# Performance work log

Hardware: AMD Instinct MI355X
Metric: run time of the kernel (lower is better)

The kernel has to match this reference:

```python
import jax, jax.numpy as jnp
from jax import lax
import numpy as np

D_MODEL = 4096
BATCH = 4
SEQ = 2048
DEPTH = 1
DEC_BATCH = 32
DEC_SEQ = 1
PAST_LEN = 8192

HEAD_DIM = 128
N_GROUPS_A = 3
HEADS_PER_GROUP = 8
N_HEADS_A = N_GROUPS_A * HEADS_PER_GROUP
WINDOWS = (128, 512, 2048)
DILATIONS = (1, 4, 16)
QBLOCK = 128
A_OUT = HEADS_PER_GROUP * HEAD_DIM
QKV_WIDTH = 3 * N_HEADS_A * HEAD_DIM
POOL_WINDOWS = (2, 4, 8, 16)
N_POOL_GROUPS = len(POOL_WINDOWS)
POOL_WIDTH = D_MODEL // 2
POOL_GROUP_WIDTH = POOL_WIDTH // N_POOL_GROUPS
POOL_OUT_GROUP = D_MODEL // N_POOL_GROUPS
POOL_HIST = max(POOL_WINDOWS) - 1
IN_WIDTH = QKV_WIDTH + POOL_WIDTH + 2 * D_MODEL
D_FF = -((-8 * D_MODEL) // (3 * 256)) * 256
RMS_EPS = 1e-6
ALIBI_MAX_EXP = 8.0


def rms_norm(x, g):
    xf = x.astype(jnp.float32)
    y = xf * lax.rsqrt(jnp.mean(xf * xf, axis=-1, keepdims=True) + RMS_EPS)
    return (y * g.astype(jnp.float32)).astype(x.dtype)


def alibi_slopes():
    s = np.array([2.0 ** (-ALIBI_MAX_EXP * (i + 1) / N_HEADS_A) for i in range(N_HEADS_A)], dtype=np.float32)
    return jnp.asarray(s.reshape(N_GROUPS_A, HEADS_PER_GROUP))


def project_inputs(h, w_in):
    b, t, _ = h.shape
    z = jnp.einsum('btd,de->bte', h, w_in)
    qkv = z[..., :QKV_WIDTH].reshape(b, t, 3, N_GROUPS_A, HEADS_PER_GROUP, HEAD_DIM)
    u = z[..., QKV_WIDTH:QKV_WIDTH + POOL_WIDTH]
    gates = z[..., QKV_WIDTH + POOL_WIDTH:].reshape(b, t, 2, D_MODEL)
    return qkv[:, :, 0], qkv[:, :, 1], qkv[:, :, 2], u, gates


def dilated_band_attention(q, k, v, dil, band, slopes):
    b, s_len, h, dh = q.shape
    n_sub = s_len // dil
    n_blk = -(-n_sub // QBLOCK)
    l_pad = n_blk * QBLOCK

    def to_sub(a):
        a = a.reshape(b, n_sub, dil, h, dh).transpose(0, 2, 1, 3, 4)
        return jnp.pad(a, ((0, 0), (0, 0), (0, l_pad - n_sub), (0, 0), (0, 0)))

    def windows(a):
        a = jnp.pad(a, ((0, 0), (0, 0), (QBLOCK, 0), (0, 0), (0, 0)))
        a = a.reshape(b, dil, n_blk + 1, QBLOCK, h, dh)
        return jnp.concatenate([a[:, :, :-1], a[:, :, 1:]], axis=3)

    qb = to_sub(q).reshape(b, dil, n_blk, QBLOCK, h, dh)
    kw = windows(to_sub(k))
    vw = windows(to_sub(v))
    scores = jnp.einsum('brnqhd,brnkhd->brnhqk', qb, kw,
                        preferred_element_type=jnp.float32) * (HEAD_DIM ** -0.5)
    q_idx = jnp.arange(QBLOCK)
    k_idx = jnp.arange(2 * QBLOCK) - QBLOCK
    delta = q_idx[:, None] - k_idx[None, :]
    k_sub = (jnp.arange(n_blk) * QBLOCK)[:, None, None] + k_idx[None, None, :]
    valid = (delta >= 0) & (delta <= band) & (k_sub >= 0)
    bias = -slopes[:, None, None] * (dil * delta).astype(jnp.float32)[None]
    scores = jnp.where(valid[None, None, :, None], scores + bias[None, None, None], -jnp.inf)
    m = jnp.max(scores, axis=-1)
    p = jnp.exp(scores - m[..., None])
    den = jnp.sum(p, axis=-1)
    num = jnp.einsum('brnhqk,brnkhd->brnqhd', p, vw.astype(jnp.float32))

    def from_sub(a):
        a = a.reshape((b, dil, l_pad) + a.shape[4:])[:, :, :n_sub]
        a = jnp.moveaxis(a, 1, 2)
        return a.reshape((b, s_len) + a.shape[3:])

    return from_sub(num), from_sub(jnp.swapaxes(m, 3, 4)), from_sub(jnp.swapaxes(den, 3, 4))


def dilated_cached_attention(q, k_new, v_new, k_buf, v_buf, dil, band, slopes):
    bd, t_new, h, dh = q.shape
    l_buf = k_buf.shape[1]
    kf = jnp.concatenate([k_buf, k_new.astype(k_buf.dtype)], axis=1)
    vf = jnp.concatenate([v_buf, v_new.astype(v_buf.dtype)], axis=1)
    steps = jnp.arange(band + 1)
    idx = l_buf + jnp.arange(t_new)[:, None] - dil * steps[None, :]
    valid = idx >= 0
    flat = jnp.clip(idx, 0).reshape(-1)
    kg = jnp.take(kf, flat, axis=1).reshape(bd, t_new, band + 1, h, dh)
    vg = jnp.take(vf, flat, axis=1).reshape(bd, t_new, band + 1, h, dh)
    scores = jnp.einsum('bthd,btkhd->bthk', q, kg,
                        preferred_element_type=jnp.float32) * (HEAD_DIM ** -0.5)
    scores = scores - (slopes[:, None] * (dil * steps).astype(jnp.float32)[None, :])[None, None]
    scores = jnp.where(valid[None, :, None, :], scores, -jnp.inf)
    m = jnp.max(scores, axis=-1)
    p = jnp.exp(scores - m[..., None])
    den = jnp.sum(p, axis=-1)
    num = jnp.einsum('bthk,btkhd->bthd', p, vg.astype(jnp.float32))
    return num, m, den, kf[:, t_new:], vf[:, t_new:]


def multi_scale_pool(u_hist, u_new, start_pos):
    b, t_new, _ = u_new.shape
    u = jnp.concatenate([u_hist.astype(jnp.float32), u_new.astype(jnp.float32)], axis=1)
    cs = jnp.concatenate([jnp.zeros((b, 1, POOL_WIDTH), jnp.float32), jnp.cumsum(u, axis=1)], axis=1)
    pos = start_pos + jnp.arange(t_new)
    un = u_new.astype(jnp.float32)
    outs = []
    for g, w in enumerate(POOL_WINDOWS):
        sl = slice(g * POOL_GROUP_WIDTH, (g + 1) * POOL_GROUP_WIDTH)
        tot = cs[:, POOL_HIST + 1:, sl] - cs[:, POOL_HIST + 1 - w:POOL_HIST + 1 - w + t_new, sl]
        cnt = jnp.minimum(w, pos + 1).astype(jnp.float32)
        outs.append(tot / cnt[None, :, None] - un[..., sl])
    return jnp.stack(outs, axis=2)


def finish_layer(x, attn_parts, pooled, gates, w_up_attn, w_pool_map, pool_scale, w_out,
                 norm_ffn, w_ffn_gate, w_ffn_up, w_ffn_down):
    b, t, _ = x.shape
    num = jnp.stack([p[0] for p in attn_parts])
    m = jnp.stack([p[1] for p in attn_parts])
    den = jnp.stack([p[2] for p in attn_parts])
    e = jnp.exp(m - jnp.max(m, axis=0, keepdims=True))
    attn = jnp.sum(e[..., None] * num, axis=0) / jnp.sum(e * den, axis=0)[..., None]
    a = jnp.einsum('bte,ed->btd', attn.reshape(b, t, A_OUT).astype(x.dtype), w_up_attn)
    pb = jnp.einsum('btgc,gce->btge', pooled.astype(x.dtype), w_pool_map).reshape(b, t, D_MODEL) * pool_scale
    mix = jax.nn.sigmoid(gates[:, :, 0]) * a + jax.nn.sigmoid(gates[:, :, 1]) * pb
    x = x + jnp.einsum('btd,de->bte', mix, w_out)
    hf = rms_norm(x, norm_ffn)
    ff = jax.nn.silu(jnp.einsum('btd,df->btf', hf, w_ffn_gate)) * jnp.einsum('btd,df->btf', hf, w_ffn_up)
    return x + jnp.einsum('btf,fd->btd', ff, w_ffn_down)


def setup_inputs(seed: int = 0) -> dict:
    key = jax.random.key(seed)
    ks = jax.random.split(key, 20)
    f32 = jnp.float32

    def nrm(k, shape, scale=1.0):
        return jax.random.normal(k, shape, f32) * scale

    def cache_shape(w):
        return (DEPTH, DEC_BATCH, min(w, PAST_LEN), HEADS_PER_GROUP, HEAD_DIM)

    return {
        'x_prompt': nrm(ks[0], (BATCH, SEQ, D_MODEL)),
        'x_sample': nrm(ks[1], (DEC_BATCH, DEC_SEQ, D_MODEL)),
        'cache_k_w128': nrm(ks[2], cache_shape(WINDOWS[0])),
        'cache_v_w128': nrm(ks[3], cache_shape(WINDOWS[0])),
        'cache_k_w512': nrm(ks[4], cache_shape(WINDOWS[1])),
        'cache_v_w512': nrm(ks[5], cache_shape(WINDOWS[1])),
        'cache_k_w2048': nrm(ks[6], cache_shape(WINDOWS[2])),
        'cache_v_w2048': nrm(ks[7], cache_shape(WINDOWS[2])),
        'state_pool': nrm(ks[8], (DEPTH, DEC_BATCH, POOL_HIST, POOL_WIDTH)),
        'norm_mix': 1.0 + nrm(ks[9], (DEPTH, D_MODEL), 0.02),
        'w_in': nrm(ks[10], (DEPTH, D_MODEL, IN_WIDTH), D_MODEL ** -0.5),
        'w_up_attn': nrm(ks[11], (DEPTH, A_OUT, D_MODEL), A_OUT ** -0.5),
        'w_pool_map': nrm(ks[12], (DEPTH, N_POOL_GROUPS, POOL_GROUP_WIDTH, POOL_OUT_GROUP), POOL_GROUP_WIDTH ** -0.5),
        'pool_scale': 1.0 + nrm(ks[13], (DEPTH, D_MODEL), 0.02),
        'w_out': nrm(ks[14], (DEPTH, D_MODEL, D_MODEL), D_MODEL ** -0.5),
        'norm_ffn': 1.0 + nrm(ks[15], (DEPTH, D_MODEL), 0.02),
        'w_ffn_gate': nrm(ks[16], (DEPTH, D_MODEL, D_FF), D_MODEL ** -0.5),
        'w_ffn_up': nrm(ks[17], (DEPTH, D_MODEL, D_FF), D_MODEL ** -0.5),
        'w_ffn_down': nrm(ks[18], (DEPTH, D_FF, D_MODEL), D_FF ** -0.5),
        'norm_final': 1.0 + nrm(ks[19], (D_MODEL,), 0.02),
    }


def reference(x_prompt, x_sample, cache_k_w128, cache_v_w128, cache_k_w512, cache_v_w512,
              cache_k_w2048, cache_v_w2048, state_pool, norm_mix, w_in, w_up_attn, w_pool_map,
              pool_scale, w_out, norm_ffn, w_ffn_gate, w_ffn_up, w_ffn_down, norm_final):
    slopes = alibi_slopes()
    k_caches = (cache_k_w128, cache_k_w512, cache_k_w2048)
    v_caches = (cache_v_w128, cache_v_w512, cache_v_w2048)
    xp, xs = x_prompt, x_sample
    n_prompt, seq_len = x_prompt.shape[0], x_prompt.shape[1]
    kp_out = [[] for _ in WINDOWS]
    vp_out = [[] for _ in WINDOWS]
    ksm_out = [[] for _ in WINDOWS]
    vsm_out = [[] for _ in WINDOWS]
    pool_p_out, pool_s_out = [], []
    for l in range(DEPTH):
        hp = rms_norm(xp, norm_mix[l])
        hs = rms_norm(xs, norm_mix[l])
        qp, kp, vp, up, gp = project_inputs(hp, w_in[l])
        qs, ksm, vsm, us, gs = project_inputs(hs, w_in[l])
        parts_p, parts_s = [], []
        for g in range(N_GROUPS_A):
            dil = DILATIONS[g]
            band = WINDOWS[g] // dil
            parts_p.append(dilated_band_attention(qp[:, :, g], kp[:, :, g], vp[:, :, g], dil, band, slopes[g]))
            num, m, den, kb, vb = dilated_cached_attention(
                qs[:, :, g], ksm[:, :, g], vsm[:, :, g], k_caches[g][l], v_caches[g][l], dil, band, slopes[g])
            parts_s.append((num, m, den))
            rows = min(WINDOWS[g], seq_len)
            kp_out[g].append(kp[:, seq_len - rows:, g])
            vp_out[g].append(vp[:, seq_len - rows:, g])
            ksm_out[g].append(kb)
            vsm_out[g].append(vb)
        pooled_p = multi_scale_pool(jnp.zeros((n_prompt, POOL_HIST, POOL_WIDTH), up.dtype), up, 0)
        pooled_s = multi_scale_pool(state_pool[l], us, PAST_LEN)
        pool_p_out.append(up[:, seq_len - POOL_HIST:])
        pool_s_out.append(jnp.concatenate([state_pool[l], us.astype(state_pool.dtype)], axis=1)[:, -POOL_HIST:])
        xp = finish_layer(xp, parts_p, pooled_p, gp, w_up_attn[l], w_pool_map[l], pool_scale[l], w_out[l],
                          norm_ffn[l], w_ffn_gate[l], w_ffn_up[l], w_ffn_down[l])
        xs = finish_layer(xs, parts_s, pooled_s, gs, w_up_attn[l], w_pool_map[l], pool_scale[l], w_out[l],
                          norm_ffn[l], w_ffn_gate[l], w_ffn_up[l], w_ffn_down[l])
    y_prompt = rms_norm(xp, norm_final)
    y_sample = rms_norm(xs, norm_final)
    return (y_prompt, y_sample,
            jnp.stack(kp_out[0]), jnp.stack(vp_out[0]), jnp.stack(kp_out[1]), jnp.stack(vp_out[1]),
            jnp.stack(kp_out[2]), jnp.stack(vp_out[2]), jnp.stack(pool_p_out),
            jnp.stack(ksm_out[0]), jnp.stack(vsm_out[0]), jnp.stack(ksm_out[1]), jnp.stack(vsm_out[1]),
            jnp.stack(ksm_out[2]), jnp.stack(vsm_out[2]), jnp.stack(pool_s_out))
```

## Files before the change

kernel.hip:

```cpp
#include <hip/hip_runtime.h>
#include <cstdio>
#include <cstdint>
#include <cmath>
namespace pg8 {
#define PG8_LAS __attribute__((address_space(3)))
typedef unsigned short bf16_t;
typedef short bf16x8 __attribute__((ext_vector_type(8)));
typedef float f32x4 __attribute__((ext_vector_type(4)));
typedef unsigned u32x4 __attribute__((ext_vector_type(4)));
constexpr int BM = 256, BK = 64, HALF = 128, HTB = HALF * BK * 2  , STAGE_BYTES = 8 * HTB, NXCD = 8, WGM = 8;

__host__ __device__ __forceinline__ int lds_byte(int r, int c) { const int st = (r >> 4) * 2 + (c >> 5), rr = r & 15, cc = c & 31, ob = rr * 64 + cc * 2; return st * 1024 + (ob ^ (((ob >> 9) & 1) << 5)); }
__host__ __device__ __forceinline__ void stage_rc(int b, int& R, int& C) { const int st = b / 1024, sb = b % 1024, swz = sb ^ (((sb >> 9) & 1) << 5); R = (st >> 1) * 16 + swz / 64; C = (st & 1) * 32 + (swz % 64) / 2; }
__host__ __device__ __forceinline__ int perm32(int rho) { const int n = rho >> 4, i = rho & 15; return 8 * (i >> 2) + 4 * n + (i & 3); }
template <bool PERM> __host__ __device__ __forceinline__ size_t bl_off(int row, int k, int nt) {
    const int r128 = row & 127, w = r128 & 31;
    const int R = PERM ? ((r128 & 96) + ((w >> 2) & 1) * 16 + (w >> 3) * 4 + (w & 3)) : r128;
    return (((size_t)(row >> 8) * nt + (k >> 6)) * 2 + ((row >> 7) & 1)) * 16384 + (size_t)lds_byte(R, k & 63);
}

struct Unit { int pm, pn; };
struct Gemm { const bf16_t* A; const bf16_t* Bt; int K, lda, ashift; size_t astride; };

struct StaticOrder {
    int nM, nN, nwg, G, c;
    __host__ __device__ void init(int M, int N, int G_, int c_) { nM = M / BM; nN = N / BM; nwg = nM * nN; G = G_; c = c_; }
    __host__ __device__ bool next(int i, Unit& u) const {
        const long L = (long)i * G + c; if (L >= nwg) return false;
        int wgid = (int)L; { const int q = nwg / NXCD, r = nwg % NXCD, xcd = wgid % NXCD, off = wgid / NXCD; wgid = (xcd < r ? xcd * (q + 1) : r * (q + 1) + (xcd - r) * q) + off; }
        const int nig = WGM * nN, gid = wgid / nig, fm = gid * WGM, gsz = (nM - fm) < WGM ? (nM - fm) : WGM;
        u.pm = fm + ((wgid % nig) % gsz); u.pn = (wgid % nig) / gsz; return true;
    }
    __device__ __forceinline__ void a_ready(const Unit&) const {}
    __device__ __forceinline__ void done(const Unit&) const {}
};

typedef float f32x2_cv __attribute__((ext_vector_type(2))); typedef __bf16 bf16x2_cv __attribute__((ext_vector_type(2)));
__device__ __forceinline__ unsigned cvt_pk_bf16(float lo, float hi) { const f32x2_cv v = {lo, hi}; const bf16x2_cv b = __builtin_convertvector(v, bf16x2_cv); return __builtin_bit_cast(unsigned, b); }
typedef float f32x2 __attribute__((ext_vector_type(2)));

struct NoBg { __device__ __forceinline__ void step() {} __device__ __forceinline__ void flush() {} };
template <class Epi, class Sched, bool ALIGN_EPI = false, bool SP2 = false, class Bg = NoBg>
__device__ __forceinline__ void gemm_phase(PG8_LAS unsigned char* lds, const Gemm g, const Sched& S, const Epi& E, Bg& bg) {
    const int tid = threadIdx.x, wid = __builtin_amdgcn_readfirstlane(tid >> 6), lane = tid & 63, wr = wid >> 2, wc = wid & 3, fr = lane & 15, fq = lane >> 4;
    const int K = g.K, nt = K / BK, lda = g.lda;
    unsigned voffA[2], voffB[2];
#pragma unroll
    for (int i = 0; i < 2; ++i) { int R, C; stage_rc(tid * 16 + i * 8192, R, C); const int Rb = Epi::PERM ? ((R & ~31) + perm32(R & 31)) : R;
        voffA[i] = (unsigned)(R * lda + C) * 2u; voffB[i] = (unsigned)(tid * 16 + i * 8192); (void)Rb; }
    const size_t kstep = (size_t)(BK * 2);
    const size_t kstepB = (size_t)(2 * HTB);
    const size_t hsB = (size_t)HTB, hsA = (size_t)HALF * lda * 2;
    const size_t tsB = (size_t)nt * kstepB, tsA = 2 * hsA;
    const unsigned ldsw = (unsigned)wid * 1024u;
    const int aoff = lds_byte(wr * 64 + fr, fq * 8), boff = lds_byte(wc * 32 + fr, fq * 8);
#define PG8_SA(b, h) (((b) * 2 + (h)) * HTB)
#define PG8_SB(b, h) ((4 + (b) * 2 + (h)) * HTB)
#define PG8_STAGE(bufoff, gbase, voff) do { _Pragma("unroll") for (int _i = 0; _i < 2; ++_i) \
        __builtin_amdgcn_global_load_lds((const unsigned*)((const char*)(gbase) + (voff)[_i]), (PG8_LAS unsigned*)(lds + (bufoff) + ldsw + _i * 8192), 16, 0, 0); } while (0)
#define PG8_LDA(dst, b, h) do { _Pragma("unroll") for (int m = 0; m < 4; ++m) _Pragma("unroll") for (int k = 0; k < 2; ++k) dst[m][k] = *(const PG8_LAS bf16x8*)(lds + PG8_SA(b, h) + aoff + m * 2048 + k * 1024); } while (0)
#define PG8_LDB(dst, b, h) do { _Pragma("unroll") for (int n = 0; n < 2; ++n) _Pragma("unroll") for (int k = 0; k < 2; ++k) dst[n][k] = *(const PG8_LAS bf16x8*)(lds + PG8_SB(b, h) + boff + n * 2048 + k * 1024); } while (0)
#define PG8_MMA(ai, bj, At, Bt) do { __builtin_amdgcn_s_setprio(1); _Pragma("unroll") for (int m = 0; m < 4; ++m) _Pragma("unroll") for (int n = 0; n < 2; ++n) _Pragma("unroll") for (int k = 0; k < 2; ++k) \
        acc[ai][bj][m][n] = __builtin_amdgcn_mfma_f32_16x16x32_bf16(Bt[n][k], At[m][k], acc[ai][bj][m][n], 0, 0, 0); __builtin_amdgcn_s_setprio(0); } while (0)
#define PG8_WAIT_V(n) asm volatile("s_waitcnt vmcnt(" #n ")" ::: "memory")
#define PG8_WAIT_L(n) asm volatile("s_waitcnt lgkmcnt(" #n ")" ::: "memory")
#define PG8_BAR __builtin_amdgcn_s_barrier()
#define PG8_SCHED __builtin_amdgcn_sched_barrier(0)
    Unit cur, nxt; int ui = 0;
    if (!S.next(0, cur)) return;
    f32x4 acc[2][2][4][2];
#pragma unroll
    for (int a = 0; a < 2; ++a)
#pragma unroll
        for (int b = 0; b < 2; ++b)
#pragma unroll
            for (int m = 0; m < 4; ++m)
// ... 231 lines not shown
    static constexpr bool PERM = false, AFTER_DRAIN = false;
    const float* xp; const float* xs; float* y; bf16_t* X1B; float* rowss;
    __device__ __forceinline__ void operator()(const f32x4 (&acc)[2][2][4][2], const Unit& u, int wr, int wc, int fr, int fq) const {
        const int col0 = u.pn * BM + wc * 32 + 4 * fq, rbase = u.pm * BM + wr * 64 + fr;
        typedef unsigned u32x2v __attribute__((ext_vector_type(2)));
#pragma unroll
        for (int ai = 0; ai < 2; ++ai) {
            f32x4 xin[4][2][2];
#pragma unroll
            for (int m = 0; m < 4; ++m) { const int row = rbase + ai * HALF + m * 16; const int rc = row < MREAL ? row : MREAL - 1;
                const float* xr = (rc < MPR ? xp + (size_t)rc * D : xs + (size_t)(rc - MPR) * D) + col0;
#pragma unroll
                for (int bj = 0; bj < 2; ++bj)
#pragma unroll
                    for (int n = 0; n < 2; ++n) xin[m][bj][n] = *(const f32x4*)(xr + bj * HALF + n * 16); }
            EPI_FENCE();
#pragma unroll
            for (int m = 0; m < 4; ++m) { const int row = rbase + ai * HALF + m * 16; const bool real = row < MREAL; float ss = 0.f;
#pragma unroll
                for (int bj = 0; bj < 2; ++bj)
#pragma unroll
                    for (int n = 0; n < 2; ++n) { const f32x4 o = acc[ai][bj][m][n] + xin[m][bj][n];
                        if (real) *(f32x4*)(y + (size_t)row * D + col0 + bj * HALF + n * 16) = o;
                        u32x2v w; w.x = cvt_pk_bf16(o[0], o[1]); w.y = cvt_pk_bf16(o[2], o[3]); *(u32x2v*)(X1B + (size_t)row * D + col0 + bj * HALF + n * 16) = w;
                        ss += (o[0] * o[0] + o[1] * o[1]) + (o[2] * o[2] + o[3] * o[3]); }
                ss += __shfl_xor(ss, 16); ss += __shfl_xor(ss, 32);
                if (fq == 0 && real) atomicAdd(rowss + row, ss); }
            EPI_FENCE();
        }
    }
};
struct EpiFF {
    static constexpr bool PERM = true, AFTER_DRAIN = false;
    const float* rowss; bf16_t* FFB;
    __device__ __forceinline__ void operator()(const f32x4 (&acc)[2][2][4][2], const Unit& u, int wr, int wc, int fr, int fq) const {
        const int col0 = u.pn * HALF + wc * 32 + 8 * fq, rbase = u.pm * BM + wr * 64 + fr;
        float rs[2][4];
#pragma unroll
        for (int ai = 0; ai < 2; ++ai)
#pragma unroll
            for (int m = 0; m < 4; ++m) rs[ai][m] = rowss[rbase + ai * HALF + m * 16];
        EPI_FENCE();
#pragma unroll
        for (int ai = 0; ai < 2; ++ai)
#pragma unroll
            for (int m = 0; m < 4; ++m) { const int row = rbase + ai * HALF + m * 16; const float r = 1.0f / sqrtf(rs[ai][m] * (1.0f / D) + RMS_EPS);
                u32x4 w; float o[8];
// ... 175 lines not shown
__device__ __forceinline__ float wave_max(float v) {
#pragma unroll
    for (int o = 1; o < 64; o <<= 1) v = fmaxf(v, __shfl_xor(v, o));
    return v;
}
template <bool PERM>
__device__ __forceinline__ void p0_transpose_item(const float* W, int K, int N, bf16* WT, int k0, int n0, int out_row0, const float* kscale, LAS float* scr, int lane) {
    float wv[32];
#pragma unroll
    for (int i = 0; i < 32; ++i) wv[i] = W[(size_t)(k0 + 2 * i + (lane >> 5)) * N + n0 + (lane & 31)];
    if (kscale) {
#pragma unroll
        for (int i = 0; i < 32; ++i) wv[i] *= kscale[k0 + 2 * i + (lane >> 5)]; }
#pragma unroll
    for (int i = 0; i < 32; ++i) scr[(2 * i + (lane >> 5)) * 33 + (lane & 31)] = wv[i];
    LDS_WAIT(); asm volatile("" ::: "memory");
    const int c = lane & 7;
#pragma unroll
    for (int j = 0; j < 4; ++j) { const int n = (lane >> 3) + 8 * j; const LAS float* s = scr + (8 * c) * 33 + n;
        v4u o; o.x = pk2(s[0 * 33], s[1 * 33]); o.y = pk2(s[2 * 33], s[3 * 33]); o.z = pk2(s[4 * 33], s[5 * 33]); o.w = pk2(s[6 * 33], s[7 * 33]);
        *(GAS v4u*)((GAS char*)WT + pg8::bl_off<PERM>(out_row0 + n, k0 + 8 * c, K >> 6)) = o; }
    LDS_WAIT(); asm volatile("" ::: "memory");
}
__device__ __forceinline__ void rms_row_to_bf16(const float* xrow, const float* gain, bf16* orow, int lane) {
    const GAS f32x4* xr = (const GAS f32x4*)xrow + lane; const GAS f32x4* gr = (const GAS f32x4*)gain + lane;
    f32x4 v[16]; float s = 0.f;
#pragma unroll
    for (int j = 0; j < 16; ++j) { v[j] = xr[64 * j]; s += (v[j].x * v[j].x + v[j].y * v[j].y) + (v[j].z * v[j].z + v[j].w * v[j].w); }
    const float rstd = 1.0f / sqrtf(wave_sum(s) * (1.0f / D) + RMS_EPS);
    GAS v2u* o8 = (GAS v2u*)orow + lane;
#pragma unroll
    for (int j = 0; j < 16; ++j) { const f32x4 g = gr[64 * j]; v2u w; w.x = pk2(v[j].x * rstd * g.x, v[j].y * rstd * g.y); w.y = pk2(v[j].z * rstd * g.z, v[j].w * rstd * g.w); o8[64 * j] = w; }
}
__device__ __forceinline__ void p0_cache_copy(const float* src, float* dst, int W, int gt, int NT) {
    const int per = (W - 1) * 256; const int total = NSMP * per;
    const GAS f32x4* s4 = (const GAS f32x4*)src; GAS f32x4* d4 = (GAS f32x4*)dst;
    for (int i0 = gt; i0 < total; i0 += 4 * NT) {
        f32x4 v[4]; int di[4];
#pragma unroll
        for (int k = 0; k < 4; ++k) { const int i = i0 + k * NT; const int n = i / per, rem = i - n * per; di[k] = n * W * 256 + rem; if (i < total) v[k] = s4[(size_t)di[k] + 256]; }
#pragma unroll
        for (int k = 0; k < 4; ++k) { const int i = i0 + k * NT; if (i < total) d4[(size_t)di[k]] = v[k]; }
    }
}
__device__ __forceinline__ void p0_prologue(Frame& F) {
    LAS float* scr = (LAS float*)(F.lds + RING_OFF + F.wave * 16384);
    const int gw = F.vcu * NWAVES + F.wave, NGW = F.G * NWAVES;
    bf16* WIN = (bf16*)(F.ws + WS_WIN); bf16* WUP = (bf16*)(F.ws + WS_WUP); bf16* WPL = (bf16*)(F.ws + WS_WPL); bf16* WOUT = (bf16*)(F.ws + WS_WOUT); bf16* WGU = (bf16*)(F.ws + WS_WGU); bf16* WDN = (bf16*)(F.ws + WS_WDN);
    constexpr int IT_IN = (D / 64) * (INW / 32), IT_UP = (GW / 64) * (D / 32), IT_PL1 = (512 / 64) * (GW / 32), IT_PL = 4 * IT_PL1, IT_OUT = (D / 64) * (D / 32), IT_G = (D / 64) * (FF / 32), IT_DN = (FF / 64) * (D / 32);
    constexpr int NITEMS = IT_IN + IT_UP + IT_PL + IT_OUT + IT_DN;
    for (int it = gw; it < NITEMS; it += NGW) {
        int r = it;
        if (r < IT_IN) { const int nb = r % (INW / 32), kb = r / (INW / 32); p0_transpose_item<true>(F.p_WIN, D, INW, WIN, 64 * kb, 32 * nb, 32 * nb, nullptr, scr, F.lane); continue; } r -= IT_IN;
        if (r < IT_UP) { const int nb = r % (D / 32), kb = r / (D / 32); p0_transpose_item<true>(F.p_WUP, GW, D, WUP, 64 * kb, 32 * nb, 32 * nb, nullptr, scr, F.lane); continue; } r -= IT_UP;
        if (r < IT_PL) { const int g = r / IT_PL1, q = r % IT_PL1, nb = q % (GW / 32), kb = q / (GW / 32);
            p0_transpose_item<true>(F.p_WPOOL + (size_t)g * 512 * GW, 512, GW, WPL, 64 * kb, 32 * nb, g * GW + 32 * nb, nullptr, scr, F.lane); continue; } r -= IT_PL;
        if (r < IT_OUT) { const int nb = r % (D / 32), kb = r / (D / 32); p0_transpose_item<false>(F.p_WOUT, D, D, WOUT, 64 * kb, 32 * nb, 32 * nb, nullptr, scr, F.lane); continue; } r -= IT_OUT;
        { const int nb = r % (D / 32), kb = r / (D / 32); p0_transpose_item<false>(F.p_WD, FF, D, WDN, 64 * kb, 32 * nb, 32 * nb, nullptr, scr, F.lane); }
    }
    bf16* HN = (bf16*)(F.ws + WS_HN);
    for (int m = gw; m < MP; m += NGW) {
        if (m < MPR) rms_row_to_bf16(F.p_XP + (size_t)m * D, F.p_NMIX, HN + (size_t)m * D, F.lane);
        else if (m < MREAL) rms_row_to_bf16(F.p_XS + (size_t)(m - MPR) * D, F.p_NMIX, HN + (size_t)m * D, F.lane);
        else { GAS v4u* o = (GAS v4u*)(HN + (size_t)m * D) + F.lane;
#pragma unroll
            for (int j = 0; j < 8; ++j) o[64 * j] = (v4u){0u, 0u, 0u, 0u}; }
    }
    const int gt = F.vcu * (NWAVES * 64) + F.tid, NT = F.G * NWAVES * 64;
    { float* rs = (float*)(F.ws + WS_CTL) + CW_RSS; for (int i = gt; i < MP; i += NT) rs[i] = 0.f; }
    { const GAS f32x4* s4 = (const GAS f32x4*)F.p_SP; GAS f32x4* d4 = (GAS f32x4*)(F.out + O_PS); constexpr int per = (PHIST - 1) * (PW / 4), tot = NSMP * per;
      for (int i = gt; i < tot; i += NT) { const int n = i / per, rem = i - n * per; d4[(size_t)n * PHIST * (PW / 4) + rem] = s4[(size_t)n * PHIST * (PW / 4) + (PW / 4) + rem]; } }
}

__device__ __forceinline__ void p2_convert_wgu(Frame& F, LAS float* scr, int gwave, int ngw) {
    bf16* WGU = (bf16*)(F.ws + WS_WGU); constexpr int IT_G = (D / 64) * (FF / 32);
    for (int r = gwave; r < 2 * IT_G; r += ngw) { const int up = r >= IT_G ? 1 : 0, q = r - up * IT_G, nb = q % (FF / 32), kb = q / (FF / 32), n0 = 32 * nb;
        if (up) p0_transpose_item<true>(F.p_WU, D, FF, WGU, 64 * kb, n0, (n0 >> 7) * 256 + (n0 & 127) + 128, F.p_NFFN, scr, F.lane);
        else    p0_transpose_item<true>(F.p_WG, D, FF, WGU, 64 * kb, n0, (n0 >> 7) * 256 + (n0 & 127), F.p_NFFN, scr, F.lane); }
}
__device__ __forceinline__ float alibi_slope_log2e(int g, int h) { return exp2f(-8.0f * (float)(g * 8 + h + 1) / 24.0f) * 1.4426950408889634f; }
__device__ __forceinline__ float dot8(v4u a, v4u b) {
    return (bflo(a.x) * bflo(b.x) + bfhi(a.x) * bfhi(b.x)) + (bflo(a.y) * bflo(b.y) + bfhi(a.y) * bfhi(b.y)) + (bflo(a.z) * bflo(b.z) + bfhi(a.z) * bfhi(b.z)) + (bflo(a.w) * bflo(b.w) + bfhi(a.w) * bfhi(b.w));
}
__device__ __forceinline__ void attn_naive_prompt(const bf16* QB, const bf16* KB, const bf16* VB, bf16* ATT, int m, int j, LAS float* pl, int lane) {
    const int t = m & (SEQ - 1);
    float Mx = -INFINITY, den = 0.f, a0 = 0.f, a1 = 0.f;
#pragma unroll 1
    for (int g = 0; g < 3; ++g) {
        const int d = g == 0 ? 1 : (g == 1 ? 4 : 16); const int tq = t / d; const int nk = (tq < 128 ? tq : 128) + 1;
// ... 201 lines not shown
        f32x4 nw[16];
#pragma unroll
        for (int u = 0; u < 16; ++u) nw[u] = *(const GAS f32x4*)(ub + (size_t)(t0 + s0 + u) * PW);
#pragma unroll
        for (int u = 0; u < 16; ++u) { const int s_ = s0 + u, t = t0 + s_; const f32x4 x = nw[u];
            tot = tot + (x - ring[s_ % WN]); ring[s_ % WN] = x;
            const int cn = t + 1 < WN ? t + 1 : WN; const float ic = 1.0f / (float)cn;
            v2u o; o.x = pk2(tot.x * ic - x.x, tot.y * ic - x.y); o.y = pk2(tot.z * ic - x.z, tot.w * ic - x.w);
            *(GAS v2u*)(pb + (size_t)t * PW) = o; }
    }
}
__device__ __forceinline__ void pool_naive(const Frame& F, const float* UB, bf16* PL, int gt, int NT) {
    constexpr int C4 = PW / 4, NCH = SEQ / 32;
    for (int i = gt; i < NB * NCH * C4; i += NT) {
        const int c4 = i % C4, rc = (i / C4) % NCH, b = i / (C4 * NCH), c = 4 * c4; const int grp = __builtin_amdgcn_readfirstlane(c >> 9);
        if (grp == 0) pool_chunk<2>(UB, PL, b, 32 * rc, c); else if (grp == 1) pool_chunk<4>(UB, PL, b, 32 * rc, c); else if (grp == 2) pool_chunk<8>(UB, PL, b, 32 * rc, c); else pool_chunk<16>(UB, PL, b, 32 * rc, c);
    }
    for (int i = gt; i < NSMP * C4; i += NT) {
        const int n = i / C4, c = 4 * (i - n * C4); const int grp = __builtin_amdgcn_readfirstlane(c >> 9);
        if (grp == 0) pool_task<2>(UB, F.p_SP, PL, MPR + n, c); else if (grp == 1) pool_task<4>(UB, F.p_SP, PL, MPR + n, c); else if (grp == 2) pool_task<8>(UB, F.p_SP, PL, MPR + n, c); else pool_task<16>(UB, F.p_SP, PL, MPR + n, c);
    }
}
constexpr int SK_RED_PITCH = 33;
template <int NACC, bool PERM>
__device__ __forceinline__ void skinny_partial(const bf16* A, int lda, const bf16* B, int brow0, int K, LAS float* red, int wave, int lane) {
    const int r32 = lane & 31, hh = lane >> 5, ks = K >> 3, nst = ks >> 4, nt = K >> 6; const unsigned ku0 = (unsigned)(__builtin_amdgcn_readfirstlane(wave) * ks);
    const bf16* ap = A + (size_t)r32 * lda + wave * ks + 8 * hh;
    const GAS char* bb = (const GAS char*)B;
    const unsigned rb0 = (unsigned)pg8::bl_off<PERM>(brow0 + r32, 0, nt), x5 = rb0 & 32u, rbase = (rb0 ^ x5) + 16u * (unsigned)hh;
    const unsigned loE = rbase + (x5 ^ ((ku0 & 16u) << 1)), loO = loE ^ 32u;
    f32x16 acc0, acc1;
#pragma unroll
    for (int i = 0; i < 16; ++i) { acc0[i] = 0.f; acc1[i] = 0.f; }
#pragma unroll 16
    for (int s_ = 0; s_ < nst; ++s_) {
        const bf16x8_t af = *(const GAS bf16x8_t*)(ap + 16 * s_);
        const unsigned ku = ku0 + 16u * (unsigned)s_; const GAS char* sb = bb + (size_t)((ku >> 6) * 32768u + ((ku >> 5) & 1u) * 1024u); const unsigned bo = (s_ & 1) ? loO : loE;
        const bf16x8_t bf0 = *(const GAS bf16x8_t*)(sb + bo);
        acc0 = __builtin_amdgcn_mfma_f32_32x32x16_bf16(af, bf0, acc0, 0, 0, 0);
        if (NACC == 2) { const bf16x8_t bf1 = *(const GAS bf16x8_t*)(sb + bo + 16384); acc1 = __builtin_amdgcn_mfma_f32_32x32x16_bf16(af, bf1, acc1, 0, 0, 0); }
    }
    LAS float* rw = red + wave * (NACC * 32 * SK_RED_PITCH);
#pragma unroll
    for (int i = 0; i < 16; ++i) { rw[crow16(i, hh) * SK_RED_PITCH + r32] = acc0[i]; if (NACC == 2) rw[(32 + crow16(i, hh)) * SK_RED_PITCH + r32] = acc1[i]; }
}
template <int NACC>
__device__ __forceinline__ void skinny_reduce(LAS const float* red, int tid, float (&v)[NACC][2]) {
    const int row = tid >> 4, c = (tid & 15) * 2;
#pragma unroll
    for (int a = 0; a < NACC; ++a) { float s0 = 0.f, s1 = 0.f;
#pragma unroll
        for (int w = 0; w < NWAVES; ++w) { const LAS float* p = red + w * (NACC * 32 * SK_RED_PITCH) + (a * 32 + row) * SK_RED_PITCH + c; s0 += p[0]; s1 += p[1]; }
        v[a][0] = s0; v[a][1] = s1; }
}
__device__ __forceinline__ void skinny_share(int nmain, int G, int c, int& idx, int& share) { const int first = nmain % G; if (first == 0) { idx = c; share = G; } else { idx = c - first; share = G - first; } }

__device__ __forceinline__ void final_norm_row(float* yrow, const float* gain, int lane) {
    GAS f32x4* xr = (GAS f32x4*)yrow + lane; const GAS f32x4* gr = (const GAS f32x4*)gain + lane;
    f32x4 v[16]; float s = 0.f;
#pragma unroll
// ... 7 lines not shown
__device__ __forceinline__ float sigm(float x) { return __builtin_amdgcn_rcpf(1.0f + __builtin_amdgcn_exp2f(-1.4426950408889634f * x)); }
__device__ __forceinline__ void sk_emit_in(bf16* QB, size_t qkv_stride, bf16* GB, float* UB, float* out, float qscale, int n, int col, float v0, float v1) {
    const size_t m = (size_t)(MPR + n);
    if (col < 3 * QKVW) {
        const int which = col / QKVW, c3 = col - which * QKVW; const float sc = which == 0 ? qscale : 1.0f;
        *(GAS unsigned*)(QB + (size_t)which * qkv_stride + m * QKVW + c3) = cvtpk(v0 * sc, v1 * sc);
        if (which != 0) { const int g = c3 / GW, cg = c3 - g * GW, W = g == 0 ? 128 : (g == 1 ? 512 : 2048);
            float* os = out + (g == 0 ? (which == 1 ? O_KS0 : O_VS0) : g == 1 ? (which == 1 ? O_KS1 : O_VS1) : (which == 1 ? O_KS2 : O_VS2)) + ((size_t)n * W + (W - 1)) * GW + cg;
            *(GAS f32x2e*)os = (f32x2e){v0, v1}; }
    } else if (col < 3 * QKVW + PW) {
        const int c = col - 3 * QKVW; *(GAS f32x2e*)(UB + m * PW + c) = (f32x2e){v0, v1}; *(GAS f32x2e*)(out + O_PS + ((size_t)n * PHIST + (PHIST - 1)) * PW + c) = (f32x2e){v0, v1};
    } else { const int c = col - (3 * QKVW + PW); *(GAS unsigned*)(GB + m * (2 * D) + c) = cvtpk(sigm(v0), sigm(v1)); }
}
__device__ __forceinline__ void sk_emit_pool(const bf16* GB, const float* pscale, bf16* T, int n, int col, float v0, float v1) {
    const size_t m = (size_t)(MPR + n); const unsigned g = *(const GAS unsigned*)(GB + m * (2 * D) + D + col); const f32x2e ps = *(const GAS f32x2e*)(pscale + col);
    *(GAS unsigned*)(T + m * D + col) = cvtpk(v0 * ps.x * bflo(g), v1 * ps.y * bfhi(g));
}
__device__ __forceinline__ void sk_emit_up(const bf16* GB, const bf16* T, bf16* MIX, int n, int col, float v0, float v1) {
    const size_t m = (size_t)(MPR + n); const unsigned g = *(const GAS unsigned*)(GB + m * (2 * D) + col), t = *(const GAS unsigned*)(T + m * D + col);
    *(GAS unsigned*)(MIX + m * D + col) = cvtpk(v0 * bflo(g) + bflo(t), v1 * bfhi(g) + bfhi(t));
}
__device__ __forceinline__ void sk_emit_out(const float* xs, float* y, bf16* X1B, float* rowss, int n, int col, float v0, float v1, int tid) {
    const size_t m = (size_t)(MPR + n); const f32x2e x = *(const GAS f32x2e*)(xs + (size_t)n * D + col); const float o0 = x.x + v0, o1 = x.y + v1;
    *(GAS f32x2e*)(y + m * D + col) = (f32x2e){o0, o1}; *(GAS unsigned*)(X1B + m * D + col) = cvtpk(o0, o1);
    float ss = o0 * o0 + o1 * o1; ss += __shfl_xor(ss, 1); ss += __shfl_xor(ss, 2); ss += __shfl_xor(ss, 4); ss += __shfl_xor(ss, 8);
    if ((tid & 15) == 0) atomicAdd(rowss + m, ss);
}
__device__ __forceinline__ void sk_emit_ff(const float* rowss, bf16* FFB, int n, int f, float g0, float g1, float u0, float u1) {
    const size_t m = (size_t)(MPR + n); const float r = 1.0f / sqrtf(rowss[m] * (1.0f / D) + RMS_EPS); g0 *= r; g1 *= r; u0 *= r; u1 *= r;
    *(GAS unsigned*)(FFB + m * FF + f) = cvtpk(g0 * sigm(g0) * u0, g1 * sigm(g1) * u1);
}
__device__ __forceinline__ void sk_emit_down(float* y, int n, int col, float v0, float v1) {
    GAS f32x2e* p = (GAS f32x2e*)(y + (size_t)(MPR + n) * D + col); const f32x2e b = *p; *p = (f32x2e){b.x + v0, b.y + v1};
}

__device__ __forceinline__ int lane_now() { int l; asm volatile("v_mbcnt_lo_u32_b32 %0, -1, 0\n\tv_mbcnt_hi_u32_b32 %0, -1, %0" : "=v"(l)); return l; }
struct BgStream {
    unsigned long long src, dst, pdst, dump;
    unsigned left;
    f32x4 data; unsigned voff;
    __device__ __forceinline__ void init(const float* k0, const float* v0, const float* k1, const float* v1, const float* k2, const float* v2, float* out, unsigned char* dump_, int gwave) {
        dump = (unsigned long long)(uintptr_t)dump_; pdst = dump; src = (unsigned long long)(uintptr_t)k0; dst = dump; left = 0u;
        const int slot = gwave & 31; if (slot >= 24) return;
        const int w = (gwave >> 5) * 24 + slot; const float* sb; size_t db; int W, n, start, count;
        if (w < 1088) { const int t = w / 544, rem = w - t * 544, piece = rem % 17; n = rem / 17; W = 2048; start = piece * 482; count = (start + 482 <= 8188) ? 482 : 8188 - start; if (t == 0) { sb = k2; db = O_KS2; } else { sb = v2; db = O_VS2; } }
        else if (w < 1408) { const int rem0 = w - 1088, t = rem0 / 160, r2 = rem0 - t * 160, piece = r2 % 5; n = r2 / 5; W = 512; start = piece * 409; count = (start + 409 <= 2044) ? 409 : 2044 - start; if (t == 0) { sb = k1; db = O_KS1; } else { sb = v1; db = O_VS1; } }
        else { const int rem0 = w - 1408, t = rem0 >> 6, r2 = rem0 & 63; n = r2 >> 1; W = 128; start = (r2 & 1) * 254; count = 254; if (t == 0) { sb = k0; db = O_KS0; } else { sb = v0; db = O_VS0; } }
// ... 26 lines not shown
    __syncthreads();
    XcdBarrier bar; bar.bar = (unsigned*)(F.ctl + CW_BAR); bar.x = 0; bar.st = nullptr;
    if (N_LAUNCHES != PER_PHASE) bar = xcd_barrier_post((unsigned*)(F.ctl + CW_BAR), F.MISC + 8);
#define GRID_BAR() do { if (N_LAUNCHES != PER_PHASE) xcd_barrier(bar); } while (0)
    const int lo = args.ph_lo, hi = args.ph_hi;
#define IN(k) (lo <= (k) && (k) < hi)
#define BOTH(k) (IN(k) && IN((k) + 1))
    bf16* WIN = (bf16*)(F.ws + WS_WIN); bf16* WUP = (bf16*)(F.ws + WS_WUP); bf16* WPL = (bf16*)(F.ws + WS_WPL); bf16* WOUT = (bf16*)(F.ws + WS_WOUT); bf16* WGU = (bf16*)(F.ws + WS_WGU); bf16* WDN = (bf16*)(F.ws + WS_WDN);
    bf16* HN = (bf16*)(F.ws + WS_HN); bf16* QB = (bf16*)(F.ws + WS_QB); bf16* KB = (bf16*)(F.ws + WS_KB); bf16* VB = (bf16*)(F.ws + WS_VB); float* UB = (float*)(F.ws + WS_UB); bf16* GB = (bf16*)(F.ws + WS_GB);
    bf16* ATT = (bf16*)(F.ws + WS_ATT); bf16* PL = (bf16*)(F.ws + WS_PL); bf16* TB = (bf16*)(F.ws + WS_T); bf16* MIX = (bf16*)(F.ws + WS_MIX); bf16* X1B = (bf16*)(F.ws + WS_X1B); bf16* FFB = (bf16*)(F.ws + WS_FFB);
    float* rowss = (float*)(args.ws + WS_CTL) + CW_RSS;
    bf16* NUMB = (bf16*)(F.ws + WS_FFB); float* MLB = (float*)(F.ws + WS_FFB + 64 * MiB);
    const int gw = F.vcu * NWAVES + F.wave, NGW = F.G * NWAVES;
    pg8::NoBg nobg;
    BgStream bgs; bgs.init(F.p_CK0, F.p_CV0, F.p_CK1, F.p_CV1, F.p_CK2, F.p_CV2, F.out, F.ws + WS_DUMP + (size_t)(F.vcu * NWAVES + F.wave) * 1024, F.vcu * NWAVES + F.wave); bgs.begin(lane_now());
    LAS float* SKRED = (LAS float*)(F.lds + RING_OFF);

    if (IN(0)) { p0_prologue(F); if (BOTH(0)) GRID_BAR(); }

    if (IN(1)) {
        pg8::Gemm g{HN, WIN, D, D, 30, 0}; pg8::StaticOrder S; S.init(MPR, INW, F.G, (int)blockIdx.x);
        static_assert(WS_KB - WS_QB == WS_VB - WS_KB, "q/k/v buffers equally spaced");
        pg8::EpiIn E{QB, (WS_KB - WS_QB) / 2, GB, UB, F.out, 0.08838834764831845f * 1.4426950408889634f};
        pg8::gemm_phase<pg8::EpiIn, pg8::StaticOrder, true, true>(F.lds + RING_OFF, g, S, E, nobg);
        { int idx, share; skinny_share((MPR / 256) * (INW / 256), F.G, (int)blockIdx.x, idx, share);
          if (idx >= 0) for (int t = idx; t < INW / 32; t += share) {
              skinny_partial<1, true>(HN + (size_t)MPR * D, D, WIN, 32 * t, D, SKRED, F.wave, F.lane); LDS_WAIT(); __syncthreads();
              float v[1][2]; skinny_reduce<1>(SKRED, F.tid, v);
              sk_emit_in(QB, (WS_KB - WS_QB) / 2, GB, UB, F.out, 0.08838834764831845f * 1.4426950408889634f, F.tid >> 4, 32 * t + 2 * (F.tid & 15), v[0][0], v[0][1]); __syncthreads(); } }
        if (BOTH(1)) GRID_BAR();
    }

    if (IN(2)) {
        LAS unsigned char* wb = F.lds + RING_OFF + F.wave * 16384;
        LAS float* pl = (LAS float*)(wb + 9216);
        _Pragma("unroll 1") for (int ph = 0; ph < 2; ++ph) {
            if ((ph == 0) == (F.wave < 4)) p2_convert_wgu(F, (LAS float*)wb, gw, NGW);
            else { for (int it = gw; it < NB * 3 * NH * 64; it += NGW) attn_mfma_tile(QB, KB, VB, NUMB, MLB, it, wb, F.lane); }
        }
        if (F.wave < 3) { const int t = F.vcu * 3 + F.wave;
            if (t < NSMP * NH * 3) { const int gq = t % 3, nj = t / 3, n = nj >> 3, j = nj & 7;
                if (gq == 0) attn_sample_partial<0>(F.p_CK0, F.p_CV0, F.out, QB, NUMB, MLB, n, j, pl, F.lane);
                else if (gq == 1) attn_sample_partial<1>(F.p_CK1, F.p_CV1, F.out, QB, NUMB, MLB, n, j, pl, F.lane);
                else attn_sample_partial<2>(F.p_CK2, F.p_CV2, F.out, QB, NUMB, MLB, n, j, pl, F.lane); } }
        pool_naive(F, UB, PL, F.vcu * (NWAVES * 64) + F.tid, F.G * NWAVES * 64);
        if (BOTH(2)) GRID_BAR();
    }

    if (IN(3)) {
        attn_combine(NUMB, MLB, ATT, F.vcu * (NWAVES * 64) + F.tid, F.G * NWAVES * 64);
// ... 15 lines not shown
          if (idx >= 0) for (int t = idx; t < D / 32; t += share) {
              skinny_partial<1, true>(ATT + (size_t)MPR * GW, GW, WUP, 32 * t, GW, SKRED, F.wave, F.lane); LDS_WAIT(); __syncthreads();
              float v[1][2]; skinny_reduce<1>(SKRED, F.tid, v);
              sk_emit_up(GB, TB, MIX, F.tid >> 4, 32 * t + 2 * (F.tid & 15), v[0][0], v[0][1]); __syncthreads(); } }
        if (BOTH(4)) GRID_BAR();
    }

    if (IN(5)) {
        pg8::Gemm g{MIX, WOUT, D, D, 30, 0}; pg8::StaticOrder S; S.init(MPR, D, F.G, (int)blockIdx.x);
        pg8::EpiOut E{F.p_XP, F.p_XS, F.out + O_Y, X1B, rowss};
        pg8::gemm_phase<pg8::EpiOut, pg8::StaticOrder, true, true>(F.lds + RING_OFF, g, S, E, nobg);
        { int idx, share; skinny_share((MPR / 256) * (D / 256), F.G, (int)blockIdx.x, idx, share);
          if (idx >= 0) for (int t = idx; t < D / 32; t += share) {
              skinny_partial<1, false>(MIX + (size_t)MPR * D, D, WOUT, 32 * t, D, SKRED, F.wave, F.lane); LDS_WAIT(); __syncthreads();
              float v[1][2]; skinny_reduce<1>(SKRED, F.tid, v);
              sk_emit_out(F.p_XS, F.out + O_Y, X1B, rowss, F.tid >> 4, 32 * t + 2 * (F.tid & 15), v[0][0], v[0][1], F.tid); __syncthreads(); } }
        if (BOTH(5)) GRID_BAR();
    }

    if (IN(6)) {
        pg8::Gemm g{X1B, WGU, D, D, 30, 0}; pg8::StaticOrder S; S.init(MPR, 2 * FF, F.G, (int)blockIdx.x);
        pg8::EpiFF E{rowss, FFB};
        bgs.begin(lane_now());
        pg8::gemm_phase<pg8::EpiFF, pg8::StaticOrder, true, true, BgStream>(F.lds + RING_OFF, g, S, E, bgs);
        { int idx, share; skinny_share((MPR / 256) * (2 * FF / 256), F.G, (int)blockIdx.x, idx, share);
          if (idx >= 0) for (int t = idx; t < FF / 32; t += share) { const int f0 = 32 * t;
              skinny_partial<2, true>(X1B + (size_t)MPR * D, D, WGU, (f0 >> 7) * 256 + (f0 & 127), D, SKRED, F.wave, F.lane); LDS_WAIT(); __syncthreads();
              float v[2][2]; skinny_reduce<2>(SKRED, F.tid, v);
              sk_emit_ff(rowss, FFB, F.tid >> 4, f0 + 2 * (F.tid & 15), v[0][0], v[0][1], v[1][0], v[1][1]); __syncthreads(); } }
        if (BOTH(6)) GRID_BAR();
    }

    if (IN(7)) {
        pg8::Gemm g{FFB, WDN, FF, FF, 30, 0}; pg8::StaticOrder S; S.init(MPR, D, F.G, (int)blockIdx.x);
        pg8::EpiDown E{F.out + O_Y};
        bgs.begin(lane_now());
        pg8::gemm_phase<pg8::EpiDown, pg8::StaticOrder, true, true, BgStream>(F.lds + RING_OFF, g, S, E, bgs);
        { int idx, share; skinny_share((MPR / 256) * (D / 256), F.G, (int)blockIdx.x, idx, share);
          if (idx >= 0) for (int t = idx; t < D / 32; t += share) {
              skinny_partial<1, false>(FFB + (size_t)MPR * FF, FF, WDN, 32 * t, FF, SKRED, F.wave, F.lane); LDS_WAIT(); __syncthreads();
              float v[1][2]; skinny_reduce<1>(SKRED, F.tid, v);
              sk_emit_down(F.out + O_Y, F.tid >> 4, 32 * t + 2 * (F.tid & 15), v[0][0], v[0][1]); __syncthreads(); } }
        if (BOTH(7)) GRID_BAR();
    }

    if (IN(8)) {
        bgs.begin(lane_now());
        while (bgs.left) { asm volatile("s_waitcnt vmcnt(0)" ::: "memory"); bgs.step(); }
        bgs.flush();
        { const int ln = lane_now(); for (int m = gw; m < MREAL; m += NGW) final_norm_row(F.out + O_Y + (size_t)m * D, F.p_NFIN, ln); }
// ... 29 lines not shown
```

Before: 3.873 ms.

## Write GEMM A operands in pre-tiled LDS-image layout for contiguous staging

The producers of the input-projection and FFN-gate A operands (the RMSNorm output HN and the residual bf16 copy X1B) now write their results directly in the blocked, swizzled LDS-image layout already used for the weights. The GEMM stages these operands with contiguous per-tile offsets instead of strided row gathers, and the skinny decode path reads A through the same blocked layout. This is meant to make A-tile global-to-LDS loads fully contiguous and cut address arithmetic, at the cost of scattered, less coalesced stores in the producing epilogues and normalization.

```diff
diff --git a/kernel.hip b/kernel.hip
--- a/kernel.hip
+++ b/kernel.hip
@@ -40,18 +40,18 @@
 typedef float f32x2 __attribute__((ext_vector_type(2)));
 
 struct NoBg { __device__ __forceinline__ void step() {} __device__ __forceinline__ void flush() {} };
-template <class Epi, class Sched, bool ALIGN_EPI = false, bool SP2 = false, class Bg = NoBg>
+template <class Epi, class Sched, bool ALIGN_EPI = false, bool SP2 = false, class Bg = NoBg, bool AIMG = false>
 __device__ __forceinline__ void gemm_phase(PG8_LAS unsigned char* lds, const Gemm g, const Sched& S, const Epi& E, Bg& bg) {
     const int tid = threadIdx.x, wid = __builtin_amdgcn_readfirstlane(tid >> 6), lane = tid & 63, wr = wid >> 2, wc = wid & 3, fr = lane & 15, fq = lane >> 4;
     const int K = g.K, nt = K / BK, lda = g.lda;
     unsigned voffA[2], voffB[2];
 #pragma unroll
     for (int i = 0; i < 2; ++i) { int R, C; stage_rc(tid * 16 + i * 8192, R, C); const int Rb = Epi::PERM ? ((R & ~31) + perm32(R & 31)) : R;
-        voffA[i] = (unsigned)(R * lda + C) * 2u; voffB[i] = (unsigned)(tid * 16 + i * 8192); (void)Rb; }
-    const size_t kstep = (size_t)(BK * 2);
+        voffA[i] = AIMG ? (unsigned)(tid * 16 + i * 8192) : (unsigned)(R * lda + C) * 2u; voffB[i] = (unsigned)(tid * 16 + i * 8192); (void)Rb; }
+    const size_t kstep = AIMG ? (size_t)(2 * HTB) : (size_t)(BK * 2);
     const size_t kstepB = (size_t)(2 * HTB);
-    const size_t hsB = (size_t)HTB, hsA = (size_t)HALF * lda * 2;
-    const size_t tsB = (size_t)nt * kstepB, tsA = 2 * hsA;
+    const size_t hsB = (size_t)HTB, hsA = AIMG ? (size_t)HTB : (size_t)HALF * lda * 2;
+    const size_t tsB = (size_t)nt * kstepB, tsA = AIMG ? (size_t)nt * kstep : 2 * hsA;
     const unsigned ldsw = (unsigned)wid * 1024u;
     const int aoff = lds_byte(wr * 64 + fr, fq * 8), boff = lds_byte(wc * 32 + fr, fq * 8);
 #define PG8_SA(b, h) (((b) * 2 + (h)) * HTB)
@@ -329,7 +329,7 @@
 #pragma unroll
                     for (int n = 0; n < 2; ++n) { const f32x4 o = acc[ai][bj][m][n] + xin[m][bj][n];
                         if (real) *(f32x4*)(y + (size_t)row * D + col0 + bj * HALF + n * 16) = o;
-                        u32x2v w; w.x = cvt_pk_bf16(o[0], o[1]); w.y = cvt_pk_bf16(o[2], o[3]); *(u32x2v*)(X1B + (size_t)row * D + col0 + bj * HALF + n * 16) = w;
+                        u32x2v w; w.x = cvt_pk_bf16(o[0], o[1]); w.y = cvt_pk_bf16(o[2], o[3]); *(u32x2v*)((char*)X1B + bl_off<false>(row, col0 + bj * HALF + n * 16, D / 64)) = w;
                         ss += (o[0] * o[0] + o[1] * o[1]) + (o[2] * o[2] + o[3] * o[3]); }
                 ss += __shfl_xor(ss, 16); ss += __shfl_xor(ss, 32);
                 if (fq == 0 && real) atomicAdd(rowss + row, ss); }
@@ -551,15 +551,15 @@
         *(GAS v4u*)((GAS char*)WT + pg8::bl_off<PERM>(out_row0 + n, k0 + 8 * c, K >> 6)) = o; }
     LDS_WAIT(); asm volatile("" ::: "memory");
 }
-__device__ __forceinline__ void rms_row_to_bf16(const float* xrow, const float* gain, bf16* orow, int lane) {
+__device__ __forceinline__ void rms_row_to_bf16(const float* xrow, const float* gain, bf16* obase, int m, int lane) {
     const GAS f32x4* xr = (const GAS f32x4*)xrow + lane; const GAS f32x4* gr = (const GAS f32x4*)gain + lane;
     f32x4 v[16]; float s = 0.f;
 #pragma unroll
     for (int j = 0; j < 16; ++j) { v[j] = xr[64 * j]; s += (v[j].x * v[j].x + v[j].y * v[j].y) + (v[j].z * v[j].z + v[j].w * v[j].w); }
     const float rstd = 1.0f / sqrtf(wave_sum(s) * (1.0f / D) + RMS_EPS);
-    GAS v2u* o8 = (GAS v2u*)orow + lane;
-#pragma unroll
-    for (int j = 0; j < 16; ++j) { const f32x4 g = gr[64 * j]; v2u w; w.x = pk2(v[j].x * rstd * g.x, v[j].y * rstd * g.y); w.y = pk2(v[j].z * rstd * g.z, v[j].w * rstd * g.w); o8[64 * j] = w; }
+    GAS char* ob = (GAS char*)obase + pg8::bl_off<false>(m, 4 * lane, D / 64);
+#pragma unroll
+    for (int j = 0; j < 16; ++j) { const f32x4 g = gr[64 * j]; v2u w; w.x = pk2(v[j].x * rstd * g.x, v[j].y * rstd * g.y); w.y = pk2(v[j].z * rstd * g.z, v[j].w * rstd * g.w); *(GAS v2u*)(ob + (size_t)j * (4 * 32768)) = w; }
 }
 __device__ __forceinline__ void p0_cache_copy(const float* src, float* dst, int W, int gt, int NT) {
     const int per = (W - 1) * 256; const int total = NSMP * per;
@@ -589,11 +589,11 @@
     }
     bf16* HN = (bf16*)(F.ws + WS_HN);
     for (int m = gw; m < MP; m += NGW) {
-        if (m < MPR) rms_row_to_bf16(F.p_XP + (size_t)m * D, F.p_NMIX, HN + (size_t)m * D, F.lane);
-        else if (m < MREAL) rms_row_to_bf16(F.p_XS + (size_t)(m - MPR) * D, F.p_NMIX, HN + (size_t)m * D, F.lane);
-        else { GAS v4u* o = (GAS v4u*)(HN + (size_t)m * D) + F.lane;
-#pragma unroll
-            for (int j = 0; j < 8; ++j) o[64 * j] = (v4u){0u, 0u, 0u, 0u}; }
+        if (m < MPR) rms_row_to_bf16(F.p_XP + (size_t)m * D, F.p_NMIX, HN, m, F.lane);
+        else if (m < MREAL) rms_row_to_bf16(F.p_XS + (size_t)(m - MPR) * D, F.p_NMIX, HN, m, F.lane);
+        else { GAS char* o = (GAS char*)HN + pg8::bl_off<false>(m, 8 * F.lane, D / 64);
+#pragma unroll
+            for (int j = 0; j < 8; ++j) *(GAS v4u*)(o + (size_t)j * (8 * 32768)) = (v4u){0u, 0u, 0u, 0u}; }
     }
     const int gt = F.vcu * (NWAVES * 64) + F.tid, NT = F.G * NWAVES * 64;
     { float* rs = (float*)(F.ws + WS_CTL) + CW_RSS; for (int i = gt; i < MP; i += NT) rs[i] = 0.f; }
@@ -841,20 +841,21 @@
     }
 }
 constexpr int SK_RED_PITCH = 33;
-template <int NACC, bool PERM>
+template <int NACC, bool PERM, bool AIMG = false>
 __device__ __forceinline__ void skinny_partial(const bf16* A, int lda, const bf16* B, int brow0, int K, LAS float* red, int wave, int lane) {
     const int r32 = lane & 31, hh = lane >> 5, ks = K >> 3, nst = ks >> 4, nt = K >> 6; const unsigned ku0 = (unsigned)(__builtin_amdgcn_readfirstlane(wave) * ks);
     const bf16* ap = A + (size_t)r32 * lda + wave * ks + 8 * hh;
     const GAS char* bb = (const GAS char*)B;
     const unsigned rb0 = (unsigned)pg8::bl_off<PERM>(brow0 + r32, 0, nt), x5 = rb0 & 32u, rbase = (rb0 ^ x5) + 16u * (unsigned)hh;
+    const unsigned ra0 = (unsigned)pg8::bl_off<false>(MPR + r32, 0, nt), ax5 = ra0 & 32u, aloE = ((ra0 ^ ax5) + 16u * (unsigned)hh) + (ax5 ^ ((ku0 & 16u) << 1)), aloO = aloE ^ 32u;
     const unsigned loE = rbase + (x5 ^ ((ku0 & 16u) << 1)), loO = loE ^ 32u;
     f32x16 acc0, acc1;
 #pragma unroll
     for (int i = 0; i < 16; ++i) { acc0[i] = 0.f; acc1[i] = 0.f; }
 #pragma unroll 16
     for (int s_ = 0; s_ < nst; ++s_) {
-        const bf16x8_t af = *(const GAS bf16x8_t*)(ap + 16 * s_);
         const unsigned ku = ku0 + 16u * (unsigned)s_; const GAS char* sb = bb + (size_t)((ku >> 6) * 32768u + ((ku >> 5) & 1u) * 1024u); const unsigned bo = (s_ & 1) ? loO : loE;
+        const bf16x8_t af = AIMG ? *(const GAS bf16x8_t*)((const GAS char*)A + (size_t)((ku >> 6) * 32768u + ((ku >> 5) & 1u) * 1024u) + ((s_ & 1) ? aloO : aloE)) : *(const GAS bf16x8_t*)(ap + 16 * s_);
         const bf16x8_t bf0 = *(const GAS bf16x8_t*)(sb + bo);
         acc0 = __builtin_amdgcn_mfma_f32_32x32x16_bf16(af, bf0, acc0, 0, 0, 0);
         if (NACC == 2) { const bf16x8_t bf1 = *(const GAS bf16x8_t*)(sb + bo + 16384); acc1 = __builtin_amdgcn_mfma_f32_32x32x16_bf16(af, bf1, acc1, 0, 0, 0); }
@@ -908,7 +909,7 @@
 }
 __device__ __forceinline__ void sk_emit_out(const float* xs, float* y, bf16* X1B, float* rowss, int n, int col, float v0, float v1, int tid) {
     const size_t m = (size_t)(MPR + n); const f32x2e x = *(const GAS f32x2e*)(xs + (size_t)n * D + col); const float o0 = x.x + v0, o1 = x.y + v1;
-    *(GAS f32x2e*)(y + m * D + col) = (f32x2e){o0, o1}; *(GAS unsigned*)(X1B + m * D + col) = cvtpk(o0, o1);
+    *(GAS f32x2e*)(y + m * D + col) = (f32x2e){o0, o1}; *(GAS unsigned*)((GAS char*)X1B + pg8::bl_off<false>((int)m, col, D / 64)) = cvtpk(o0, o1);
     float ss = o0 * o0 + o1 * o1; ss += __shfl_xor(ss, 1); ss += __shfl_xor(ss, 2); ss += __shfl_xor(ss, 4); ss += __shfl_xor(ss, 8);
     if ((tid & 15) == 0) atomicAdd(rowss + m, ss);
 }
@@ -981,10 +982,10 @@
         pg8::Gemm g{HN, WIN, D, D, 30, 0}; pg8::StaticOrder S; S.init(MPR, INW, F.G, (int)blockIdx.x);
         static_assert(WS_KB - WS_QB == WS_VB - WS_KB, "q/k/v buffers equally spaced");
         pg8::EpiIn E{QB, (WS_KB - WS_QB) / 2, GB, UB, F.out, 0.08838834764831845f * 1.4426950408889634f};
-        pg8::gemm_phase<pg8::EpiIn, pg8::StaticOrder, true, true>(F.lds + RING_OFF, g, S, E, nobg);
+        pg8::gemm_phase<pg8::EpiIn, pg8::StaticOrder, true, true, pg8::NoBg, true>(F.lds + RING_OFF, g, S, E, nobg);
         { int idx, share; skinny_share((MPR / 256) * (INW / 256), F.G, (int)blockIdx.x, idx, share);
           if (idx >= 0) for (int t = idx; t < INW / 32; t += share) {
-              skinny_partial<1, true>(HN + (size_t)MPR * D, D, WIN, 32 * t, D, SKRED, F.wave, F.lane); LDS_WAIT(); __syncthreads();
+              skinny_partial<1, true, true>(HN, D, WIN, 32 * t, D, SKRED, F.wave, F.lane); LDS_WAIT(); __syncthreads();
               float v[1][2]; skinny_reduce<1>(SKRED, F.tid, v);
               sk_emit_in(QB, (WS_KB - WS_QB) / 2, GB, UB, F.out, 0.08838834764831845f * 1.4426950408889634f, F.tid >> 4, 32 * t + 2 * (F.tid & 15), v[0][0], v[0][1]); __syncthreads(); } }
         if (BOTH(1)) GRID_BAR();
@@ -1046,10 +1047,10 @@
         pg8::Gemm g{X1B, WGU, D, D, 30, 0}; pg8::StaticOrder S; S.init(MPR, 2 * FF, F.G, (int)blockIdx.x);
         pg8::EpiFF E{rowss, FFB};
         bgs.begin(lane_now());
-        pg8::gemm_phase<pg8::EpiFF, pg8::StaticOrder, true, true, BgStream>(F.lds + RING_OFF, g, S, E, bgs);
+        pg8::gemm_phase<pg8::EpiFF, pg8::StaticOrder, true, true, BgStream, true>(F.lds + RING_OFF, g, S, E, bgs);
         { int idx, share; skinny_share((MPR / 256) * (2 * FF / 256), F.G, (int)blockIdx.x, idx, share);
           if (idx >= 0) for (int t = idx; t < FF / 32; t += share) { const int f0 = 32 * t;
-              skinny_partial<2, true>(X1B + (size_t)MPR * D, D, WGU, (f0 >> 7) * 256 + (f0 & 127), D, SKRED, F.wave, F.lane); LDS_WAIT(); __syncthreads();
+              skinny_partial<2, true, true>(X1B, D, WGU, (f0 >> 7) * 256 + (f0 & 127), D, SKRED, F.wave, F.lane); LDS_WAIT(); __syncthreads();
               float v[2][2]; skinny_reduce<2>(SKRED, F.tid, v);
               sk_emit_ff(rowss, FFB, F.tid >> 4, f0 + 2 * (F.tid & 15), v[0][0], v[0][1], v[1][0], v[1][1]); __syncthreads(); } }
         if (BOTH(6)) GRID_BAR();
```

Result: no change. 3.853 ms (-0.5%).
